# Optimization experiments

Measured on AMD Instinct MI355X. Metric: run time of the kernel, lower is better.

Reference implementation:

```python
import math
import jax
import jax.numpy as jnp
from jax import lax
import numpy as np

D_MODEL = 1024
BATCH = 2
SEQ = 8192
DEPTH = 2
DEC_BATCH = 16
DEC_SEQ = 4096

BRANCH_W = 512
N_BRANCH = 4
RWKV_HEADS = 8
RWKV_HD = 64
W_LORA = 64
A_LORA = 64
G_LORA = 128
DIFF_HEADS = 4
DIFF_HD = 64
DIFF_VD = 128
ROPE_DIM = DIFF_HD // 4
ROPE_THETA = 500000.0
Q_BLOCK = 128
FNET_GROUPS = 4
FNET_GD = BRANCH_W // FNET_GROUPS
POOL_GROUPS = 4
POOL_GD = BRANCH_W // POOL_GROUPS
POOL_WINDOWS = (2, 4, 8, 16)
D_FF = 2816
LN_EPS = 1e-5
LNX_EPS = 64e-5
RMS_EPS = 1e-5

RWKV_COLS = 3 * BRANCH_W + 2 * W_LORA + 2 * A_LORA + G_LORA
DIFF_COLS = 2 * DIFF_HEADS * 2 * DIFF_HD + DIFF_HEADS * DIFF_VD
FNET_COLS = BRANCH_W
POOL_COLS = BRANCH_W
GATE_COLS = N_BRANCH * D_MODEL
OFF_DIFF = RWKV_COLS
OFF_FNET = OFF_DIFF + DIFF_COLS
OFF_POOL = OFF_FNET + FNET_COLS
OFF_GATE = OFF_POOL + POOL_COLS
N_IN = OFF_GATE + GATE_COLS


def layer_norm(x, g=None, b=None, eps=LN_EPS):
    xf = x.astype(jnp.float32)
    mu = jnp.mean(xf, axis=-1, keepdims=True)
    var = jnp.mean(jnp.square(xf - mu), axis=-1, keepdims=True)
    y = (xf - mu) * lax.rsqrt(var + eps)
    if g is not None:
        y = y * g.astype(jnp.float32) + b.astype(jnp.float32)
    return y.astype(x.dtype)


def swiglu(h, w_in, w_out):
    u = h @ w_in
    a, b = jnp.split(u, 2, axis=-1)
    return (jax.nn.silu(a) * b) @ w_out


def centred_shift(t):
    tp = jnp.pad(t, ((0, 0), (1, 1), (0, 0)))
    return 0.5 * (tp[:, :-2] + tp[:, 2:])


def wkv7_scan(r, w, k, v, kk, a, reverse):
    B, S, H, N = r.shape
    tm = lambda t: jnp.swapaxes(t, 0, 1)

    def step(state, inp):
        r_t, w_t, k_t, v_t, kk_t, a_t = inp
        sa = jnp.einsum('bhvk,bhk->bhv', state, -kk_t)
        state = (state * w_t[:, :, None, :]
                 + sa[..., None] * (kk_t * a_t)[:, :, None, :]
                 + v_t[..., None] * k_t[:, :, None, :])
        y = jnp.einsum('bhvk,bhk->bhv', state, r_t)
        return state, y

    s0 = jnp.zeros((B, H, N, N), jnp.float32)
    _, ys = lax.scan(step, s0, (tm(r), tm(w), tm(k), tm(v), tm(kk), tm(a)), reverse=reverse)
    return tm(ys)


def rwkv7_mixer(p, mu, w0, w2, a0, a2, g2, k_k, k_a, r_k, lnx_g, lnx_b):
    dt = p.dtype
    B, S, _ = p.shape
    p = p.astype(jnp.float32)
    p = p + (centred_shift(p) - p) * mu
    sizes = (BRANCH_W, BRANCH_W, BRANCH_W, W_LORA, W_LORA, A_LORA, A_LORA)
    r, k, v, w1f, w1b, a1f, a1b, g1 = jnp.split(p, list(np.cumsum(sizes)), axis=-1)
    heads = lambda t: t.reshape(B, S, RWKV_HEADS, RWKV_HD)
    kk = heads(k * k_k)
    kk = kk / jnp.maximum(jnp.sqrt(jnp.sum(kk * kk, axis=-1, keepdims=True)), 1e-12)
    y = 0.0
    k_sum = 0.0
    for d, (w1, a1) in enumerate(((w1f, a1f), (w1b, a1b))):
        w_log = -jax.nn.softplus(-(w0[d] + jnp.tanh(w1) @ w2[d])) - 0.5
        decay = jnp.exp(-jnp.exp(w_log))
        a = jax.nn.sigmoid(a0[d] + a1 @ a2[d])
        k_d = k * (1.0 + (a - 1.0) * k_a)
        y = y + wkv7_scan(heads(r), heads(decay), heads(k_d), heads(v), kk, heads(a), reverse=(d == 1))
        k_sum = k_sum + k_d
    ym = jnp.mean(y, axis=-1, keepdims=True)
    yv = jnp.mean(jnp.square(y - ym), axis=-1, keepdims=True)
    y = ((y - ym) * lax.rsqrt(yv + LNX_EPS)).reshape(B, S, BRANCH_W) * lnx_g + lnx_b
    bonus = jnp.sum(heads(r * (0.5 * k_sum) * r_k), axis=-1, keepdims=True) * heads(v)
    y = y + bonus.reshape(B, S, BRANCH_W)
    g = jax.nn.sigmoid(g1) @ g2
    return (y * g).astype(dt)


def rope_tables(S):
    inv = ROPE_THETA ** (-jnp.arange(0, ROPE_DIM, 2, dtype=jnp.float32) / ROPE_DIM)
    ang = jnp.arange(S, dtype=jnp.float32)[:, None] * inv[None, :]
    return jnp.cos(ang), jnp.sin(ang)


def apply_partial_rope(x, cos, sin):
    half = ROPE_DIM // 2
    c = cos[None, :, None, None, :]
    s = sin[None, :, None, None, :]
    xr = x[..., :ROPE_DIM].astype(jnp.float32)
    x1, x2 = xr[..., :half], xr[..., half:]
    rot = jnp.concatenate([x1 * c - x2 * s, x1 * s + x2 * c], axis=-1).astype(x.dtype)
    return jnp.concatenate([rot, x[..., ROPE_DIM:]], axis=-1)


def diff_attention(p, lam, norm_g, lam_init):
    B, S, _ = p.shape
    H = DIFF_HEADS
    nq = H * 2 * DIFF_HD
    q = p[..., :nq].reshape(B, S, H, 2, DIFF_HD)
    k = p[..., nq:2 * nq].reshape(B, S, H, 2, DIFF_HD)
    v = p[..., 2 * nq:].reshape(B, S, H, DIFF_VD)
    cos, sin = rope_tables(S)
    q = apply_partial_rope(q, cos, sin)
    k = apply_partial_rope(k, cos, sin)
    q = q.transpose(0, 2, 3, 1, 4) * (DIFF_HD ** -0.5)
    k = k.transpose(0, 2, 3, 1, 4)
    v = v.transpose(0, 2, 1, 3)
    lf = lam.astype(jnp.float32)
    lam_full = jnp.exp(jnp.sum(lf[0] * lf[1])) - jnp.exp(jnp.sum(lf[2] * lf[3])) + lam_init
    nb = S // Q_BLOCK
    qb = q.reshape(B, H, 2, nb, Q_BLOCK, DIFF_HD).transpose(3, 0, 1, 2, 4, 5)

    def attend(qblk):
        s = jnp.einsum('bhjqd,bhjkd->bhjqk', qblk, k, preferred_element_type=jnp.float32)
        pr = jax.nn.softmax(s, axis=-1)
        a = pr[:, :, 0] - lam_full * pr[:, :, 1]
        return jnp.einsum('bhqk,bhkv->bhqv', a.astype(v.dtype), v)

    o = lax.map(attend, qb)
    o = o.transpose(1, 0, 3, 2, 4).reshape(B, S, H, DIFF_VD).astype(jnp.float32)
    o = o * lax.rsqrt(jnp.mean(o * o, axis=-1, keepdims=True) + RMS_EPS) * norm_g * (1.0 - lam_init)
    return o.reshape(B, S, H * DIFF_VD).astype(p.dtype)


def fourier_mixer(p):
    B, S, _ = p.shape
    xg = p.reshape(B, S, FNET_GROUPS, FNET_GD).astype(jnp.float32)
    f = jnp.fft.fftn(xg, axes=(1, 3), norm='ortho').real
    return f.reshape(B, S, FNET_COLS).astype(p.dtype)


def pool_mixer(p, scale):
    B, S, _ = p.shape
    xg = p.reshape(B, S, POOL_GROUPS, POOL_GD).astype(jnp.float32)
    cs = jnp.concatenate([jnp.zeros((B, 1, POOL_GROUPS, POOL_GD), jnp.float32), jnp.cumsum(xg, axis=1)], axis=1)
    half = jnp.array([w // 2 for w in POOL_WINDOWS], jnp.int32)[None, :]
    t = jnp.arange(S, dtype=jnp.int32)[:, None]
    lo = jnp.clip(t - half, 0, S)
    hi = jnp.clip(t + half, 0, S)
    gi = jnp.arange(POOL_GROUPS, dtype=jnp.int32)[None, :]
    win_sum = cs[:, hi, gi, :] - cs[:, lo, gi, :]
    count = (hi - lo).astype(jnp.float32)[None, :, :, None]
    pooled = win_sum / count - xg
    return (pooled.reshape(B, S, POOL_COLS) * scale).astype(p.dtype)


def encoder_layer(x, c, lam_init, ada_w, ada_b, ln_g, ln_b, ffa_w_in, ffa_w_out, ffb_w_in, ffb_w_out,
                  w_in, rwkv_mu, rwkv_w0, rwkv_w2, rwkv_a0, rwkv_a2, rwkv_g2, rwkv_kk, rwkv_ka, rwkv_rk,
                  rwkv_lnx_g, rwkv_lnx_b, diff_lam, diff_norm_g, pool_scale, w_branch, w_out):
    B, S, D = x.shape
    alpha = (2.0 * DEPTH) ** 0.25
    mod = (jax.nn.silu(c) @ ada_w + ada_b).reshape(B, 9, 1, D)

    def modulate(t, j):
        return layer_norm(t) * (1.0 + mod[:, 3 * j + 1]) + mod[:, 3 * j]

    def post(t, update, j):
        return layer_norm(alpha * t + (1.0 + mod[:, 3 * j + 2]) * update, ln_g[j], ln_b[j])

    x = post(x, 0.5 * swiglu(modulate(x, 0), ffa_w_in, ffa_w_out), 0)
    h = modulate(x, 1)
    p = h @ w_in
    y_rwkv = rwkv7_mixer(p[..., :OFF_DIFF], rwkv_mu, rwkv_w0, rwkv_w2, rwkv_a0, rwkv_a2, rwkv_g2,
                         rwkv_kk, rwkv_ka, rwkv_rk, rwkv_lnx_g, rwkv_lnx_b)
    y_diff = diff_attention(p[..., OFF_DIFF:OFF_FNET], diff_lam, diff_norm_g, lam_init)
    y_fnet = fourier_mixer(p[..., OFF_FNET:OFF_POOL])
    y_pool = pool_mixer(p[..., OFF_POOL:OFF_GATE], pool_scale)
    gates = jax.nn.sigmoid(p[..., OFF_GATE:].astype(jnp.float32)).astype(x.dtype).reshape(B, S, N_BRANCH, D)
    branches = jnp.stack([y_rwkv, y_diff, y_fnet, y_pool], axis=2)
    proj = jnp.einsum('bsnc,ncd->bsnd', branches, w_branch)
    merged = jnp.sum(gates * proj, axis=2)
    x = post(x, merged @ w_out, 1)
    x = post(x, 0.5 * swiglu(modulate(x, 2), ffb_w_in, ffb_w_out), 2)
    return x


def setup_inputs(seed: int = 0) -> dict:
    key = jax.random.key(seed)
    ks = jax.random.split(key, 32)
    f32 = jnp.float32
    nrm = lambda k, shape, s: jax.random.normal(k, shape, f32) * s
    beta = (8.0 * DEPTH) ** -0.25
    D = D_MODEL
    return {
        'x_prompt': nrm(ks[0], (BATCH, SEQ, D), 1.0),
        'x_sample': nrm(ks[1], (DEC_BATCH, DEC_SEQ, D), 1.0),
        'c_prompt': nrm(ks[2], (BATCH, D), 1.0),
        'c_sample': nrm(ks[3], (DEC_BATCH, D), 1.0),
        'ada_w': nrm(ks[4], (DEPTH, D, 9 * D), 0.1 * D ** -0.5),
        'ada_b': nrm(ks[5], (DEPTH, 9 * D), 0.01),
        'ln_g': 1.0 + nrm(ks[6], (DEPTH, 3, D), 0.05),
        'ln_b': nrm(ks[7], (DEPTH, 3, D), 0.02),
        'ffa_w_in': nrm(ks[8], (DEPTH, D, 2 * D_FF), D ** -0.5),
        'ffa_w_out': nrm(ks[9], (DEPTH, D_FF, D), beta * D_FF ** -0.5),
        'ffb_w_in': nrm(ks[10], (DEPTH, D, 2 * D_FF), D ** -0.5),
        'ffb_w_out': nrm(ks[11], (DEPTH, D_FF, D), beta * D_FF ** -0.5),
        'w_in': nrm(ks[12], (DEPTH, D, N_IN), D ** -0.5),
        'rwkv_mu': jax.random.uniform(ks[13], (DEPTH, RWKV_COLS), f32),
        'rwkv_w0': nrm(ks[14], (DEPTH, 2, BRANCH_W), 0.5),
        'rwkv_w2': nrm(ks[15], (DEPTH, 2, W_LORA, BRANCH_W), 0.5 * W_LORA ** -0.5),
        'rwkv_a0': nrm(ks[16], (DEPTH, 2, BRANCH_W), 0.3),
        'rwkv_a2': nrm(ks[17], (DEPTH, 2, A_LORA, BRANCH_W), 0.5 * A_LORA ** -0.5),
        'rwkv_g2': nrm(ks[18], (DEPTH, G_LORA, BRANCH_W), G_LORA ** -0.5),
        'rwkv_kk': 0.85 + nrm(ks[19], (DEPTH, BRANCH_W), 0.05),
        'rwkv_ka': 1.0 + nrm(ks[20], (DEPTH, BRANCH_W), 0.05),
        'rwkv_rk': nrm(ks[21], (DEPTH, BRANCH_W), 0.3),
        'rwkv_lnx_g': 1.0 + nrm(ks[22], (DEPTH, BRANCH_W), 0.05),
        'rwkv_lnx_b': nrm(ks[23], (DEPTH, BRANCH_W), 0.02),
        'diff_lam': nrm(ks[24], (DEPTH, 4, DIFF_HD), 0.1),
        'diff_norm_g': 1.0 + nrm(ks[25], (DEPTH, DIFF_VD), 0.05),
        'pool_scale': 1.0 + nrm(ks[26], (DEPTH, POOL_COLS), 0.1),
        'w_branch': nrm(ks[27], (DEPTH, N_BRANCH, BRANCH_W, D), BRANCH_W ** -0.5),
        'w_out': nrm(ks[28], (DEPTH, D, D), beta * D ** -0.5),
    }

# ... rest of the reference not shown
```

## Files before the change

kernel.hip:

```cpp
#include <hip/hip_runtime.h>
#include <hip/hip_cooperative_groups.h>
#include <cstdio>
#include <cstdint>
namespace cg = cooperative_groups;

typedef unsigned short bf16_t;
typedef _Float16 f16;
typedef short bf16x8 __attribute__((ext_vector_type(8)));
typedef float f32x4 __attribute__((ext_vector_type(4)));
typedef unsigned u32x4 __attribute__((ext_vector_type(4)));
typedef unsigned u32x2 __attribute__((ext_vector_type(2)));

#ifndef ONE_LAUNCH
#define ONE_LAUNCH 1
#endif
#ifndef PROBE_MASK
#define PROBE_MASK 0
#endif

constexpr int TP = 40960;
constexpr int NPASS = 2;
constexpr int NSEQ = 9;
constexpr int MT = TP / 128;
constexpr int N_IN_FULL = 8576;
constexpr float ALPHA = 1.41421356237f;

constexpr size_t OW_FA_IN = 0, OW_FA_OUT = 5767168, OW_FB_IN = 8650752, OW_FB_OUT = 14417920, OW_WIN = 17301504,
                 OW_WBR = 26083328, OW_WOUT = 28180480, OW_W2T = 29229056, OW_A2T = 29294592, OW_G2T = 29360128, WL_TOTAL = 29425664;
constexpr size_t WS_W = 0, WS_TW = 117702656, WS_MOD = 117735424, WS_HMOD = 119062528, WS_R = 202948608, WS_INVN = 1062780928, WS_CTR = 1064091648;
constexpr size_t R_RAW = 0, R_LIN = 157286400, R_WA = 188743680, R_G = 356515840, R_Q = 398458880, R_K = 440401920, R_VT = 482344960,
                 R_YFB = 524288000, R_ZC = 608174080, R_POOLP = 650117120, R_YB = 692060160, R_ACT = 0,
                 R_GATES = 0  , R_M32 = 398458880  , R_MERGED = 566231040  ;
constexpr size_t SZ512 = (size_t)TP * 512;

struct Params { const float* in[29]; float* out; unsigned char* ws; };
struct Ctx { int tid, bid, nblk, wave_s; };
__device__ __forceinline__ int tid_now(int wave_s, int z) { return wave_s * 64 + (int)__builtin_amdgcn_mbcnt_hi(~0u, __builtin_amdgcn_mbcnt_lo(~0u, (unsigned)z)); }
typedef const float* const __attribute__((address_space(4)))* ptrtab_t;
struct PV { ptrtab_t tab; float* out; unsigned char* ws;
    __device__ __forceinline__ const float* inp(int i) const { return tab[i]; } };
constexpr int NT = 512, NWV = 8;
extern __shared__ __attribute__((aligned(16))) unsigned char dyn_smem[];
constexpr int LDS_BYTES = 131072;

__device__ __forceinline__ bf16_t f2bf(float f) { unsigned u = __float_as_uint(f); u += 0x7fffu + ((u >> 16) & 1u); return (bf16_t)(u >> 16); }
__device__ __forceinline__ float bf2f(bf16_t b) { return __uint_as_float(((unsigned)b) << 16); }
__device__ __forceinline__ unsigned pack2bf(float a, float b) { unsigned r; asm("v_cvt_pk_bf16_f32 %0, %1, %2" : "=v"(r) : "v"(a), "v"(b)); return r; }
__device__ __forceinline__ float wsum(float v) {
#pragma unroll
    for (int o = 32; o > 0; o >>= 1) v += __shfl_xor(v, o);
    return v;
}
__device__ __forceinline__ float sigmoidf_(float x) { return 1.0f / (1.0f + __expf(-x)); }
template <int CTRL> __device__ __forceinline__ float dppf(float v) { return __int_as_float(__builtin_amdgcn_update_dpp(0, __float_as_int(v), CTRL, 0xF, 0xF, true)); }
__device__ __forceinline__ float red8(float v) { v += dppf<0xB1>(v); v += dppf<0x4E>(v); v += dppf<0x141>(v); return v; }

__device__ __forceinline__ int grow_of(int pass, int lt) { return lt < 8192 ? pass * 8192 + lt : 16384 + pass * 32768 + (lt - 8192); }
__device__ __forceinline__ int brow_of(int pass, int lt) { return lt < 8192 ? pass : 2 + pass * 8 + ((lt - 8192) >> 12); }
__device__ __forceinline__ int pos_of(int lt) { return lt < 8192 ? lt : ((lt - 8192) & 4095); }
__device__ __forceinline__ int seqbase_of(int sq) { return sq == 0 ? 0 : 8192 + (sq - 1) * 4096; }
__device__ __forceinline__ int seqlen_of(int sq) { return sq == 0 ? 8192 : 4096; }

__device__ __forceinline__ bf16_t* wl(const PV& P, int layer) { return (bf16_t*)(P.ws + WS_W) + (size_t)layer * WL_TOTAL; }

template <int NJ, bool SWAP>
__device__ __forceinline__ void gemm_core(const Ctx& C, f32x4 (&acc)[4][NJ], const bf16_t* __restrict__ A, int lda, const bf16_t* __restrict__ B, int ldb, int K, unsigned char* smem) {
    const int tid = C.tid & 255, lane = tid & 63, wave = tid >> 6, wm = wave >> 1, wn = wave & 1, fr = lane & 15, fq = lane >> 4;
    smem += (C.tid >> 8) * 36864;
    u32x4 ra[4], rb[NJ];
#pragma unroll
    for (int i = 0; i < 4; ++i)
#pragma unroll
        for (int j = 0; j < NJ; ++j) acc[i][j] = (f32x4){0.f, 0.f, 0.f, 0.f};
    const int lrow = tid >> 3, lkc = (tid & 7) * 8;
#pragma unroll
    for (int i = 0; i < 4; ++i) ra[i] = *(const u32x4*)(A + (size_t)(lrow + 32 * i) * lda + lkc);
// ... 207 lines not shown
            float acc[18];
#pragma unroll
            for (int b = 0; b < 18; ++b) acc[b] = 0.f;
            for (int half = 0; half < 2; ++half) {
                __syncthreads();
                for (int e = tid; e < 18 * 512; e += NT) {
                    const int b = e >> 9, kk = e & 511, k = half * 512 + kk;
                    const float cv = b < 2 ? P.inp(2)[b * 1024 + k] : P.inp(3)[(b - 2) * 1024 + k];
                    sc[e] = cv / (1.0f + __expf(-cv));
                }
                __syncthreads();
                for (int kk = ks * 64; kk < ks * 64 + 64; ++kk) {
                    const float w = aw[(size_t)(half * 512 + kk) * 9216 + n0 + nl];
#pragma unroll
                    for (int b = 0; b < 18; ++b) acc[b] += sc[b * 512 + kk] * w;
                }
            }
            __syncthreads();
#pragma unroll
            for (int b = 0; b < 18; ++b) red[(ks * 18 + b) * 64 + nl] = acc[b];
            __syncthreads();
            for (int e = tid; e < 18 * 64; e += NT) {
                const int b = e >> 6, n = e & 63;
                float s = 0.f;
#pragma unroll
                for (int k8 = 0; k8 < 8; ++k8) s += red[(k8 * 18 + b) * 64 + n];
                mod[((size_t)l * 18 + b) * 9216 + n0 + n] = s + P.inp(5)[(size_t)l * 9216 + n0 + n];
            }
        }
        __syncthreads();
    }
}

__device__ __forceinline__ void norm_phase(const Ctx& C, const PV& P, int pass, const float* lng, const float* lnb, int mod_layer, int j, bool from_input) {
    const int lane = C.tid & 63, wave = C.tid >> 6;
    bf16_t* hmod = (bf16_t*)(P.ws + WS_HMOD);
    const float* mod = (const float*)(P.ws + WS_MOD);
    const int nw = C.nblk * NWV;
    for (int lt0 = C.bid * NWV + wave; lt0 < TP; lt0 += 2 * nw) {
        f32x4 v[2][4]; int gr[2], bb[2]; bool ok[2];
#pragma unroll
        for (int u = 0; u < 2; ++u) {
            const int lt = lt0 + u * nw; ok[u] = lt < TP;
            const int ltc = ok[u] ? lt : lt0;
            gr[u] = grow_of(pass, ltc); bb[u] = brow_of(pass, ltc);
            const float* src = from_input ? (gr[u] < 16384 ? P.inp(0) + (size_t)gr[u] * 1024 : P.inp(1) + (size_t)(gr[u] - 16384) * 1024) : P.out + (size_t)gr[u] * 1024;
#pragma unroll
            for (int i = 0; i < 4; ++i) v[u][i] = *(const f32x4*)(src + i * 256 + lane * 4);
        }
        if (lng) {
            float s[2], q[2], mu[2], rs[2];
#pragma unroll
            for (int u = 0; u < 2; ++u) { s[u] = 0.f;
#pragma unroll
                for (int i = 0; i < 4; ++i) s[u] += (v[u][i][0] + v[u][i][1]) + (v[u][i][2] + v[u][i][3]); }
#pragma unroll
            for (int o = 32; o > 0; o >>= 1) { s[0] += __shfl_xor(s[0], o); s[1] += __shfl_xor(s[1], o); }
#pragma unroll
            for (int u = 0; u < 2; ++u) { mu[u] = s[u] * (1.0f / 1024.0f); q[u] = 0.f;
#pragma unroll
                for (int i = 0; i < 4; ++i) { const f32x4 dd = v[u][i] - mu[u]; q[u] += (dd[0] * dd[0] + dd[1] * dd[1]) + (dd[2] * dd[2] + dd[3] * dd[3]); } }
#pragma unroll
            for (int o = 32; o > 0; o >>= 1) { q[0] += __shfl_xor(q[0], o); q[1] += __shfl_xor(q[1], o); }
#pragma unroll
            for (int u = 0; u < 2; ++u) rs[u] = rsqrtf(q[u] * (1.0f / 1024.0f) + 1e-5f);
#pragma unroll
            for (int i = 0; i < 4; ++i) {
                const f32x4 g = *(const f32x4*)(lng + i * 256 + lane * 4), be = *(const f32x4*)(lnb + i * 256 + lane * 4);
                v[0][i] = (v[0][i] - mu[0]) * rs[0] * g + be; v[1][i] = (v[1][i] - mu[1]) * rs[1] * g + be;
            }
        }
        if (lng || from_input) {
#pragma unroll
            for (int u = 0; u < 2; ++u) if (ok[u]) {
#pragma unroll
                for (int i = 0; i < 4; ++i) *(f32x4*)(P.out + (size_t)gr[u] * 1024 + i * 256 + lane * 4) = v[u][i];
            }
        }
        if (j >= 0) {
            float s[2], q[2], mu[2], rs[2];
#pragma unroll
            for (int u = 0; u < 2; ++u) { s[u] = 0.f;
#pragma unroll
                for (int i = 0; i < 4; ++i) s[u] += (v[u][i][0] + v[u][i][1]) + (v[u][i][2] + v[u][i][3]); }
#pragma unroll
            for (int o = 32; o > 0; o >>= 1) { s[0] += __shfl_xor(s[0], o); s[1] += __shfl_xor(s[1], o); }
#pragma unroll
            for (int u = 0; u < 2; ++u) { mu[u] = s[u] * (1.0f / 1024.0f); q[u] = 0.f;
#pragma unroll
                for (int i = 0; i < 4; ++i) { const f32x4 dd = v[u][i] - mu[u]; q[u] += (dd[0] * dd[0] + dd[1] * dd[1]) + (dd[2] * dd[2] + dd[3] * dd[3]); } }
#pragma unroll
            for (int o = 32; o > 0; o >>= 1) { q[0] += __shfl_xor(q[0], o); q[1] += __shfl_xor(q[1], o); }
#pragma unroll
            for (int u = 0; u < 2; ++u) {
                rs[u] = rsqrtf(q[u] * (1.0f / 1024.0f) + 1e-5f);
                if (!ok[u]) continue;
                const float* mb = mod + ((size_t)mod_layer * 18 + bb[u]) * 9216 + (size_t)(3 * j) * 1024;
                const int lt = lt0 + u * nw;
#pragma unroll
                for (int i = 0; i < 4; ++i) {
                    const f32x4 sh = *(const f32x4*)(mb + i * 256 + lane * 4), scl = *(const f32x4*)(mb + 1024 + i * 256 + lane * 4);
                    const f32x4 hh = (v[u][i] - mu[u]) * rs[u] * (1.0f + scl) + sh;
                    u32x2 o; o.x = pack2bf(hh[0], hh[1]); o.y = pack2bf(hh[2], hh[3]);
                    *(u32x2*)(hmod + (size_t)lt * 1024 + i * 256 + lane * 4) = o;
                }
            }
        }
    }
}

__device__ __forceinline__ void ffn_up_phase(const Ctx& C, const PV& P, const bf16_t* Wt) {
    const bf16_t* hmod = (const bf16_t*)(P.ws + WS_HMOD);
    bf16_t* act = (bf16_t*)(P.ws + WS_R + R_ACT);
    int pm, pn;
    for (int it = 0; tile_order(it, C.nblk, C.bid, TP / 256, 22, pm, pn); ++it) {
        f32x4 acc[2][2][4][2];
        gemm256(C, acc, hmod, Wt, 1024, pm * 256, pn * 256);
        int z2 = 0; asm volatile("" : "+s"(z2));
        const int tid2 = tid_now(C.wave_s, z2), lane = tid2 & 63, wid = tid2 >> 6, wr = wid >> 2, wc = wid & 3, fr = lane & 15, fq = lane >> 4;
#pragma unroll
        for (int ai = 0; ai < 2; ++ai)
#pragma unroll
            for (int m = 0; m < 4; ++m) {
                const int row = pm * 256 + ai * 128 + wr * 64 + m * 16 + fr;
#pragma unroll
                for (int bj = 0; bj < 2; ++bj) {
                    const int colbase = pn * 256 + bj * 128 + wc * 32, f = (colbase >> 5) * 16 + fq * 4;
                    const f32x4 a = acc[ai][bj][m][0], bb = acc[ai][bj][m][1];
                    float o[4];
#pragma unroll
                    for (int r = 0; r < 4; ++r) o[r] = a[r] / (1.0f + __expf(-a[r])) * bb[r];
                    u32x2 w; w.x = pack2bf(o[0], o[1]); w.y = pack2bf(o[2], o[3]);
                    *(u32x2*)(act + (size_t)row * 2816 + f) = w;
                }
            }
    }
}

__device__ __forceinline__ void resid_gemm_phase(const Ctx& C, const PV& P, int pass, const bf16_t* A, int K, const bf16_t* Wt, int layer, int j, float scale) {
    const float* mod = (const float*)(P.ws + WS_MOD);
    int pm, pn;
    for (int it = 0; tile_order(it, C.nblk, C.bid, TP / 256, 4, pm, pn); ++it) {
        f32x4 acc[2][2][4][2];
        gemm256(C, acc, A, Wt, K, pm * 256, pn * 256);
        int z2 = 0; asm volatile("" : "+s"(z2));
        const int tid2 = tid_now(C.wave_s, z2), lane = tid2 & 63, wid = tid2 >> 6, wr = wid >> 2, wc = wid & 3, fr = lane & 15, fq = lane >> 4;
#pragma unroll
        for (int ai = 0; ai < 2; ++ai)
#pragma unroll
            for (int m = 0; m < 4; ++m) {
                const int lt = pm * 256 + ai * 128 + wr * 64 + m * 16 + fr;
                const int gr = grow_of(pass, lt), b = brow_of(pass, lt);
                const float* gate = mod + ((size_t)layer * 18 + b) * 9216 + (size_t)(3 * j + 2) * 1024;
#pragma unroll
                for (int bj = 0; bj < 2; ++bj)
#pragma unroll
                    for (int n = 0; n < 2; ++n) {
                        const int col = pn * 256 + bj * 128 + wc * 32 + n * 16 + fq * 4;
                        f32x4* xp = (f32x4*)(P.out + (size_t)gr * 1024 + col);
                        const f32x4 x = *xp, g = *(const f32x4*)(gate + col);
                        *xp = ALPHA * x + (1.0f + g) * scale * acc[ai][bj][m][n];
                    }
            }
    }
}

__device__ __forceinline__ void win_phase(const Ctx& C, const PV& P, int layer) {
    const bf16_t* hmod = (const bf16_t*)(P.ws + WS_HMOD);
    const bf16_t* Wt = wl(P, layer) + OW_WIN;
    unsigned char* R = P.ws + WS_R;
    f16* raw = (f16*)(R + R_RAW); bf16_t* Qb = (bf16_t*)(R + R_Q); bf16_t* Kb = (bf16_t*)(R + R_K); bf16_t* Vt = (bf16_t*)(R + R_VT);
    f16* Zc = (f16*)(R + R_ZC); f16* poolp = (f16*)(R + R_POOLP);
    typedef f16 f16x4 __attribute__((ext_vector_type(4)));
    typedef f16 f16x2 __attribute__((ext_vector_type(2)));
    int pm, pn;
    for (int it = 0; tile_order(it, C.nblk, C.bid, TP / 256, 18, pm, pn); ++it) {
        const int lt_t = pm * 256, sq = lt_t < 8192 ? 0 : 1 + ((lt_t - 8192) >> 12), lt0 = seqbase_of(sq), S = seqlen_of(sq);
        f32x4 acc[2][2][4][2];
        gemm256(C, acc, hmod, Wt, 1024, pm * 256, pn * 256);
        int z2 = 0; asm volatile("" : "+s"(z2));
        const int tid2 = tid_now(C.wave_s, z2), lane = tid2 & 63, wid = tid2 >> 6, wr = wid >> 2, wc = wid & 3, fr = lane & 15, fq = lane >> 4;
#pragma unroll
        for (int bj = 0; bj < 2; ++bj) {
            const int tn = pn * 2 + bj;
            if (tn >= 35) continue;
#pragma unroll
            for (int ai = 0; ai < 2; ++ai)
#pragma unroll
                for (int m = 0; m < 4; ++m) {
                    const int lt = pm * 256 + ai * 128 + wr * 64 + m * 16 + fr, pos = lt - lt0;
#pragma unroll
                    for (int n = 0; n < 2; ++n) {
                        const int col = tn * 128 + wc * 32 + n * 16 + fq * 4;
                        f32x4 v = acc[ai][bj][m][n];
                        if (tn < 15) {
// ... 140 lines not shown
                const int n = tn * 128 + wn * 64 + jn * 16 + fq * 4;
                typedef f16 f16x4 __attribute__((ext_vector_type(4)));
                f16x4 h;
#pragma unroll
                for (int r = 0; r < 4; ++r) {
                    float v = acc[i][jn][r];
                    if (which < 2) {
                        const float z = bias[n + r] + v;
                        v = __expf(-0.6065306597126334f * sigmoidf_(z));
                    } else if (which < 4) { v = sigmoidf_(bias[n + r] + v); }
                    h[r] = (f16)v;
                }
                *(f16x4*)(dst + (size_t)lt * 512 + n) = h;
            }
        }
    }
}

__device__ __forceinline__ void attn_items(const Ctx& C, const PV& P, int layer, int ctr_idx, unsigned char* smem) {
    unsigned char* R = P.ws + WS_R;
    const bf16_t* Qall = (const bf16_t*)(R + R_Q); const bf16_t* Kall = (const bf16_t*)(R + R_K); const bf16_t* Vall = (const bf16_t*)(R + R_VT);
    bf16_t* ydiff = (bf16_t*)(R + R_YB) + 1 * SZ512;
    const int tid = C.tid, lane = tid & 63, wave = tid >> 6, comp = wave & 1, rg = wave >> 1, fr = lane & 15, fq = lane >> 4;
    const float lam_init = layer == 0 ? 0.2f : (0.8f - 0.6f * 0.7408182206817179f);
    float lam_full;
    {
        const float* lm = P.inp(24) + (size_t)layer * 256;
        float s1 = 0.f, s2 = 0.f;
        for (int i = 0; i < 64; ++i) { s1 += lm[i] * lm[64 + i]; s2 += lm[128 + i] * lm[192 + i]; }
        lam_full = expf(s1) - expf(s2) + lam_init;
    }
    const float* normg = P.inp(25) + (size_t)layer * 128;
    unsigned* ctr = (unsigned*)(P.ws + WS_CTR) + ctr_idx;
    volatile unsigned* bc = (volatile unsigned*)(smem + 131056);
    for (;;) {
        __syncthreads();
        if (tid == 0) *bc = atomicAdd(ctr, 1u);
        __syncthreads();
        const int item = (int)*bc;
        if (item >= 1280) break;
        int sq, h, qb;
        if (item < 256) { sq = 0; h = item >> 6; qb = item & 63; } else { const int i2 = item - 256; sq = 1 + (i2 >> 7); h = (i2 >> 5) & 3; qb = i2 & 31; }
        const int lt0 = seqbase_of(sq), S = seqlen_of(sq);
        const bf16_t* Qb = Qall + (size_t)lt0 * 512; const bf16_t* Kb = Kall + (size_t)lt0 * 512; const bf16_t* Vb = Vall + (size_t)lt0 * 512 + (size_t)h * 128 * S;
        const int q0 = qb * 128 + rg * 32;
        bf16x8 bq[2][2];
#pragma unroll
        for (int qs = 0; qs < 2; ++qs)
#pragma unroll
            for (int ks = 0; ks < 2; ++ks) bq[qs][ks] = *(const bf16x8*)(Qb + ((size_t)(h * 2 + comp) * S + q0 + qs * 16 + fr) * 64 + ks * 32 + fq * 8);
        float m_run[2] = {-1e30f, -1e30f}, l_run[2] = {0.f, 0.f};
        f32x4 O[8][2];
#pragma unroll
        for (int a = 0; a < 8; ++a) { O[a][0] = (f32x4){0.f, 0.f, 0.f, 0.f}; O[a][1] = (f32x4){0.f, 0.f, 0.f, 0.f}; }
        u32x4 rk[2], rv[2];
        const int lrow = tid >> 3, lkc = (tid & 7) * 8;
#pragma unroll
        for (int i = 0; i < 2; ++i) {
            const int row = lrow + 64 * i, cm = row >> 6, key = row & 63;
            rk[i] = *(const u32x4*)(Kb + ((size_t)(h * 2 + cm) * S + key) * 64 + lkc);
            rv[i] = *(const u32x4*)(Vb + (size_t)row * S + lkc);
        }
        for (int kt0 = 0; kt0 < S; kt0 += 64) {
            __syncthreads();
#pragma unroll
            for (int i = 0; i < 2; ++i) {
                const int row = lrow + 64 * i;
// ... 113 lines not shown
    const f16x2* Zall = (const f16x2*)(R + R_ZC);
    bf16_t* yf = (bf16_t*)(R + R_YB) + 2 * SZ512;
    const float2* tw = (const float2*)(P.ws + WS_TW);
    float2* sm = (float2*)smem;
    const int tid = C.tid;
    for (int item = C.bid; item < NSEQ * 256; item += C.nblk) {
        const int sq = item >> 8, col = item & 255, g = col >> 6, cc = col & 63;
        const int lt0 = seqbase_of(sq), S = seqlen_of(sq), lg = sq == 0 ? 13 : 12;
        const f16x2* z = Zall + (size_t)lt0 * 256 + (size_t)col * S;
        __syncthreads();
        for (int s = tid; s < S; s += NT) { const f16x2 v = z[s]; sm[__brev((unsigned)s) >> (32 - lg)] = make_float2((float)v[0], (float)v[1]); }
        __syncthreads();
        for (int st = 0; st < lg; ++st) {
            const int half = 1 << st, tshift = 12 - st;
            for (int b = tid; b < (S >> 1); b += NT) {
                const int j = b & (half - 1), i0 = ((b >> st) << (st + 1)) + j, i1 = i0 + half;
                const float2 w = tw[j << tshift], u = sm[i0], x = sm[i1];
                const float2 tv = make_float2(w.x * x.x - w.y * x.y, w.x * x.y + w.y * x.x);
                sm[i0] = make_float2(u.x + tv.x, u.y + tv.y); sm[i1] = make_float2(u.x - tv.x, u.y - tv.y);
            }
            __syncthreads();
        }
        const float nrm = rsqrtf((float)S * 128.0f);
        for (int k = tid; k < S; k += NT) {
            const float2 a = sm[k], b = sm[(S - k) & (S - 1)];
            bf16_t* row = yf + (size_t)(lt0 + k) * 512 + g * 128;
            if (cc == 0) { row[0] = f2bf(0.5f * (a.x + b.x) * nrm); row[64] = f2bf(0.5f * (a.y + b.y) * nrm); }
            else { row[cc] = f2bf(a.x * nrm); row[128 - cc] = f2bf(b.x * nrm); }
        }
    }
    __syncthreads();
}

typedef float f32x2 __attribute__((ext_vector_type(2)));
template <int KT>
__device__ __forceinline__ void scan_block(const Ctx& C, const PV& P, int layer, int sq, int h, int d, int row0, unsigned char* smem) {
    constexpr int TPR = 64 / KT, ROWS = NT / TPR, CH = 16, YP = TPR / 4, NV = ROWS / 32;
    unsigned char* R = P.ws + WS_R;
    const f16* raw = (const f16*)(R + R_RAW); const f16* wa = (const f16*)(R + R_WA); f16* yfb = (f16*)(R + R_YFB);
    const float* invn = (const float*)(P.ws + WS_INVN);
    const float* mu = P.inp(13) + (size_t)layer * 1920; const float* k_k = P.inp(19) + (size_t)layer * 512; const float* k_a = P.inp(20) + (size_t)layer * 512;
    const int tid = C.tid, row = tid / TPR, q = tid % TPR;
    const int lt0 = seqbase_of(sq), S = seqlen_of(sq);
    const int ch = tid & 63, c = h * 64 + ch;
    const float mu_r = mu[c], mu_k = mu[512 + c], kkw = k_k[c], kaw = k_a[c];
    const int vr = (ROWS == 32) ? (tid & 31) : (tid & 63);
    const int vcol = 1024 + h * 64 + row0 + vr; const float mu_v = mu[vcol];
    const f16* wdec = wa + (size_t)d * SZ512; const f16* aact = wa + (size_t)(2 + d) * SZ512;
    f16* ydst = yfb + (size_t)d * SZ512;
    f32x2 s[KT / 2];
#pragma unroll
    for (int j = 0; j < KT / 2; ++j) s[j] = (f32x2){0.f, 0.f};
    f16 pr_[2][3], pk_[2][3], pa_[2], pw_[2], pv_[NV][3]; float pn_[2];
    auto prefetch = [&](int c0) {
#pragma unroll
        for (int j = 0; j < 2; ++j) {
            const int i = (tid >> 6) + 8 * j, tstep = c0 + i, t = d == 0 ? tstep : S - 1 - tstep, lt = lt0 + t;
            const int tm = t > 0 ? lt - 1 : lt, tp = t < S - 1 ? lt + 1 : lt;
            pr_[j][0] = raw[(size_t)tm * 1920 + c]; pr_[j][1] = raw[(size_t)lt * 1920 + c]; pr_[j][2] = raw[(size_t)tp * 1920 + c];
            pk_[j][0] = raw[(size_t)tm * 1920 + 512 + c]; pk_[j][1] = raw[(size_t)lt * 1920 + 512 + c]; pk_[j][2] = raw[(size_t)tp * 1920 + 512 + c];
            pa_[j] = aact[(size_t)lt * 512 + c]; pw_[j] = wdec[(size_t)lt * 512 + c]; pn_[j] = invn[(size_t)lt * 8 + h];
        }
#pragma unroll
        for (int j = 0; j < NV; ++j) {
            const int i = (ROWS == 32) ? (tid >> 5) : ((tid >> 6) + 8 * j), tstep = c0 + i, t = d == 0 ? tstep : S - 1 - tstep, lt = lt0 + t;
            const int tm = t > 0 ? lt - 1 : lt, tp = t < S - 1 ? lt + 1 : lt;
            pv_[j][0] = raw[(size_t)tm * 1920 + vcol]; pv_[j][1] = raw[(size_t)lt * 1920 + vcol]; pv_[j][2] = raw[(size_t)tp * 1920 + vcol];
// ... 175 lines not shown
    float* m32 = (float*)(R + R_M32); bf16_t* merged = (bf16_t*)(R + R_MERGED);
    const bf16_t* W = wl(P, layer) + OW_WBR;
    int pm, pn;
    for (int it = 0; tile_order(it, C.nblk, C.bid, TP / 256, 4, pm, pn); ++it) {
        for (int nb = 0; nb < 4; ++nb) {
            f32x4 acc[2][2][4][2];
            gemm256(C, acc, yb + (size_t)nb * SZ512, W + (size_t)nb * 1024 * 512, 512, pm * 256, pn * 256);
            int z2 = 0; asm volatile("" : "+s"(z2));
            const int tid2 = tid_now(C.wave_s, z2), lane = tid2 & 63, wid = tid2 >> 6, wr = wid >> 2, wc = wid & 3, fr = lane & 15, fq = lane >> 4;
#pragma unroll
            for (int ai = 0; ai < 2; ++ai)
#pragma unroll
                for (int m = 0; m < 4; ++m) {
                    const int lt = pm * 256 + ai * 128 + wr * 64 + m * 16 + fr;
#pragma unroll
                    for (int bj = 0; bj < 2; ++bj)
#pragma unroll
                        for (int n = 0; n < 2; ++n) {
                            const int col = pn * 256 + bj * 128 + wc * 32 + n * 16 + fq * 4;
                            const u32x2 gw = *(const u32x2*)(gates + (size_t)lt * 4096 + nb * 1024 + col);
                            f32x4 g; g[0] = __uint_as_float(gw.x << 16); g[1] = __uint_as_float(gw.x & 0xffff0000u); g[2] = __uint_as_float(gw.y << 16); g[3] = __uint_as_float(gw.y & 0xffff0000u);
                            f32x4 mv = g * acc[ai][bj][m][n];
                            f32x4* mp = (f32x4*)(m32 + (size_t)lt * 1024 + col);
                            if (nb > 0) mv += *mp;
                            if (nb < 3) *mp = mv;
                            else { u32x2 w; w.x = pack2bf(mv[0], mv[1]); w.y = pack2bf(mv[2], mv[3]); *(u32x2*)(merged + (size_t)lt * 1024 + col) = w; }
                        }
                    asm volatile("" ::: "memory");
                }
        }
    }
}

constexpr int PH_PER_LAYER = 15, PH_PER_PASS = 2 * PH_PER_LAYER + 1, NPHASE = 1 + NPASS * PH_PER_PASS;

__global__ void __launch_bounds__(512, 2) mk_forward(Params P0, int ph_lo, int ph_hi) {
    unsigned char* smem = dyn_smem;
    const int wave_s = __builtin_amdgcn_readfirstlane((int)threadIdx.x >> 6);
    for (int it_ = 2 * ph_lo; it_ < 2 * ph_hi; ++it_) {
        const int ph = it_ >> 1;
        if (it_ & 1) {
            if (PROBE_MASK == 0 || ph == 0) continue;
            const int r_ = (ph - 1) % PH_PER_PASS;
            if (r_ == PH_PER_PASS - 1 || !((PROBE_MASK >> (r_ % PH_PER_LAYER)) & 1)) continue;
        }
        if (it_ > 2 * ph_lo) cg::this_grid().sync();
        int z = 0; asm volatile("" : "+s"(z));
        Ctx C; C.tid = tid_now(wave_s, z); C.bid = (int)blockIdx.x + z; C.nblk = (int)gridDim.x + z; C.wave_s = wave_s;
        ptrtab_t tab = (ptrtab_t)__builtin_amdgcn_kernarg_segment_ptr();
        asm volatile("" : "+s"(tab));
        const PV P{tab, (float*)tab[29], (unsigned char*)tab[30]};
        if (ph == 0) { prep_phase(C, P, smem); continue; }
        const int q = ph - 1, pass = q / PH_PER_PASS, r = q % PH_PER_PASS;
        if (r == PH_PER_PASS - 1) { norm_phase(C, P, pass, P.inp(6) + (size_t)(1 * 3 + 2) * 1024, P.inp(7) + (size_t)(1 * 3 + 2) * 1024, 0, -1, false); continue; }
        const int layer = r / PH_PER_LAYER, lp = r % PH_PER_LAYER;
        const bf16_t* W = wl(P, layer);
        const float* lng = P.inp(6) + (size_t)layer * 3 * 1024; const float* lnb = P.inp(7) + (size_t)layer * 3 * 1024;
        unsigned char* R = P.ws + WS_R;
        switch (lp) {
            case 0:
                if (layer == 0) norm_phase(C, P, pass, nullptr, nullptr, 0, 0, true);
                else norm_phase(C, P, pass, P.inp(6) + (size_t)((layer - 1) * 3 + 2) * 1024, P.inp(7) + (size_t)((layer - 1) * 3 + 2) * 1024, layer, 0, false);
                break;
            case 1: ffn_up_phase(C, P, W + OW_FA_IN); break;
            case 2: resid_gemm_phase(C, P, pass, (const bf16_t*)(R + R_ACT), 2816, W + OW_FA_OUT, layer, 0, 0.5f); break;
            case 3: norm_phase(C, P, pass, lng, lnb, layer, 1, false); break;
            case 4: win_phase(C, P, layer); break;
            case 5: lin_pool_phase(C, P, layer); break;
            case 6: lora_phase(C, P, layer, smem); break;
            case 7:
                if (C.bid < 32) scan_block<4>(C, P, layer, 0, C.bid >> 2, (C.bid >> 1) & 1, (C.bid & 1) * 32, smem);
                else if (C.bid < 160) { const int i2 = C.bid - 32; scan_block<8>(C, P, layer, 1 + (i2 >> 4), (i2 >> 1) & 7, i2 & 1, 0, smem); }
                attn_items(C, P, layer, pass * 2 + layer, smem); fft_items(C, P, smem); break;
            case 8: finish_phase(C, P, layer); break;
            case 9: gates_phase(C, P, layer); break;
            case 10: branch_phase(C, P, layer); break;
            case 11: resid_gemm_phase(C, P, pass, (const bf16_t*)(R + R_MERGED), 1024, W + OW_WOUT, layer, 1, 1.0f); break;
            case 12: norm_phase(C, P, pass, lng + 1024, lnb + 1024, layer, 2, false); break;
            case 13: ffn_up_phase(C, P, W + OW_FB_IN); break;
            default: resid_gemm_phase(C, P, pass, (const bf16_t*)(R + R_ACT), 2816, W + OW_FB_OUT, layer, 2, 0.5f); break;
        }
    }
}

extern "C" void kernel_launch(void* const* d_in, const int* in_sizes, int n_in, void* d_out, int out_size, void* d_ws, size_t ws_size, hipStream_t stream) {
    static int grid_blocks = 0;
    if (!grid_blocks) {
        int dev = 0, cus = 0, per_cu = 0;
        (void)hipGetDevice(&dev);
        (void)hipDeviceGetAttribute(&cus, hipDeviceAttributeMultiprocessorCount, dev);
        (void)hipFuncSetAttribute((const void*)mk_forward, hipFuncAttributeMaxDynamicSharedMemorySize, LDS_BYTES);
        (void)hipOccupancyMaxActiveBlocksPerMultiprocessor(&per_cu, mk_forward, NT, LDS_BYTES);
        if (per_cu < 1) per_cu = 1;
        if (per_cu > 1) per_cu = 1;
        grid_blocks = cus * per_cu;
    }
    Params p{};
    for (int i = 0; i < 29; ++i) p.in[i] = (const float*)d_in[i];
    p.out = (float*)d_out; p.ws = (unsigned char*)d_ws;
#if ONE_LAUNCH
    int lo = 0, hi = NPHASE;
    void* args[] = {&p, &lo, &hi};
    hipError_t e = hipLaunchCooperativeKernel((void*)mk_forward, dim3(grid_blocks), dim3(NT), args, LDS_BYTES, stream);
    if (e != hipSuccess) fprintf(stderr, "cooperative launch failed: %s (grid %d)\n", hipGetErrorString(e), grid_blocks);
#else
    for (int ph = 0; ph < NPHASE; ++ph) {
        int lo = ph, hi = ph + 1;
        void* args[] = {&p, &lo, &hi};
        (void)hipLaunchCooperativeKernel((void*)mk_forward, dim3(grid_blocks), dim3(NT), args, LDS_BYTES, stream);
    }
#endif
}
```

Baseline: 24.24 ms.

## Replace grid sync with hierarchical XCD barrier and defer LayerNorm writeback into residual GEMM

Adds a two-level barrier: blocks first count per XCD, and one leader per XCD then joins a top-level counter. It replaces cooperative grid sync for every phase after the first, to cut global synchronisation latency across the many phases. Separately, norm phases no longer write the normalised x back. They store per-row mean and rstd, and the residual GEMM epilogue re-applies the LayerNorm to the raw x when it reads it, saving a full-tensor write. The custom barrier relies on spin loops with a timeout and a memset each launch, which risks subtle memory-ordering errors.

```diff
diff --git a/kernel.hip b/kernel.hip
--- a/kernel.hip
+++ b/kernel.hip
@@ -10,6 +10,7 @@
 typedef float f32x4 __attribute__((ext_vector_type(4)));
 typedef unsigned u32x4 __attribute__((ext_vector_type(4)));
 typedef unsigned u32x2 __attribute__((ext_vector_type(2)));
+typedef float f32x2 __attribute__((ext_vector_type(2)));
 
 #ifndef ONE_LAUNCH
 #define ONE_LAUNCH 1
@@ -27,7 +28,7 @@
 
 constexpr size_t OW_FA_IN = 0, OW_FA_OUT = 5767168, OW_FB_IN = 8650752, OW_FB_OUT = 14417920, OW_WIN = 17301504,
                  OW_WBR = 26083328, OW_WOUT = 28180480, OW_W2T = 29229056, OW_A2T = 29294592, OW_G2T = 29360128, WL_TOTAL = 29425664;
-constexpr size_t WS_W = 0, WS_TW = 117702656, WS_MOD = 117735424, WS_HMOD = 119062528, WS_R = 202948608, WS_INVN = 1062780928, WS_CTR = 1064091648;
+constexpr size_t WS_W = 0, WS_TW = 117702656, WS_MOD = 117735424, WS_HMOD = 119062528, WS_R = 202948608, WS_INVN = 1062780928, WS_CTR = 1064091648, WS_STATS = 1064091904, WS_BAR = 1064419584;
 constexpr size_t R_RAW = 0, R_LIN = 157286400, R_WA = 188743680, R_G = 356515840, R_Q = 398458880, R_K = 440401920, R_VT = 482344960,
                  R_YFB = 524288000, R_ZC = 608174080, R_POOLP = 650117120, R_YB = 692060160, R_ACT = 0,
                  R_GATES = 0  , R_M32 = 398458880  , R_MERGED = 566231040  ;
@@ -41,7 +42,7 @@
     __device__ __forceinline__ const float* inp(int i) const { return tab[i]; } };
 constexpr int NT = 512, NWV = 8;
 extern __shared__ __attribute__((aligned(16))) unsigned char dyn_smem[];
-constexpr int LDS_BYTES = 131072;
+constexpr int LDS_BYTES = 131072 + 64;
 
 __device__ __forceinline__ bf16_t f2bf(float f) { unsigned u = __float_as_uint(f); u += 0x7fffu + ((u >> 16) & 1u); return (bf16_t)(u >> 16); }
 __device__ __forceinline__ float bf2f(bf16_t b) { return __uint_as_float(((unsigned)b) << 16); }
@@ -315,7 +316,7 @@
     }
 }
 
-__device__ __forceinline__ void norm_phase(const Ctx& C, const PV& P, int pass, const float* lng, const float* lnb, int mod_layer, int j, bool from_input) {
+__device__ __forceinline__ void norm_phase(const Ctx& C, const PV& P, int pass, const float* lng, const float* lnb, int mod_layer, int j, bool from_input, bool write_x) {
     const int lane = C.tid & 63, wave = C.tid >> 6;
     bf16_t* hmod = (bf16_t*)(P.ws + WS_HMOD);
     const float* mod = (const float*)(P.ws + WS_MOD);
@@ -346,14 +347,17 @@
 #pragma unroll
             for (int o = 32; o > 0; o >>= 1) { q[0] += __shfl_xor(q[0], o); q[1] += __shfl_xor(q[1], o); }
 #pragma unroll
-            for (int u = 0; u < 2; ++u) rs[u] = rsqrtf(q[u] * (1.0f / 1024.0f) + 1e-5f);
+            for (int u = 0; u < 2; ++u) {
+                rs[u] = rsqrtf(q[u] * (1.0f / 1024.0f) + 1e-5f);
+                if (ok[u] && lane == 0) *(f32x2*)(P.ws + WS_STATS + (size_t)(lt0 + u * nw) * 8) = (f32x2){mu[u], rs[u]};
+            }
 #pragma unroll
             for (int i = 0; i < 4; ++i) {
                 const f32x4 g = *(const f32x4*)(lng + i * 256 + lane * 4), be = *(const f32x4*)(lnb + i * 256 + lane * 4);
                 v[0][i] = (v[0][i] - mu[0]) * rs[0] * g + be; v[1][i] = (v[1][i] - mu[1]) * rs[1] * g + be;
             }
         }
-        if (lng || from_input) {
+        if (write_x) {
 #pragma unroll
             for (int u = 0; u < 2; ++u) if (ok[u]) {
 #pragma unroll
@@ -420,7 +424,7 @@
     }
 }
 
-__device__ __forceinline__ void resid_gemm_phase(const Ctx& C, const PV& P, int pass, const bf16_t* A, int K, const bf16_t* Wt, int layer, int j, float scale) {
+__device__ __forceinline__ void resid_gemm_phase(const Ctx& C, const PV& P, int pass, const bf16_t* A, int K, const bf16_t* Wt, int layer, int j, float scale, const float* xg, const float* xb) {
     const float* mod = (const float*)(P.ws + WS_MOD);
     int pm, pn;
     for (int it = 0; tile_order(it, C.nblk, C.bid, TP / 256, 4, pm, pn); ++it) {
@@ -435,15 +439,20 @@
                 const int lt = pm * 256 + ai * 128 + wr * 64 + m * 16 + fr;
                 const int gr = grow_of(pass, lt), b = brow_of(pass, lt);
                 const float* gate = mod + ((size_t)layer * 18 + b) * 9216 + (size_t)(3 * j + 2) * 1024;
+                const float* xsrc = xg ? P.out + (size_t)gr * 1024 : (gr < 16384 ? P.inp(0) + (size_t)gr * 1024 : P.inp(1) + (size_t)(gr - 16384) * 1024);
+                f32x2 st = (f32x2){0.f, 1.f};
+                if (xg) st = *(const f32x2*)(P.ws + WS_STATS + (size_t)lt * 8);
 #pragma unroll
                 for (int bj = 0; bj < 2; ++bj)
 #pragma unroll
                     for (int n = 0; n < 2; ++n) {
                         const int col = pn * 256 + bj * 128 + wc * 32 + n * 16 + fq * 4;
-                        f32x4* xp = (f32x4*)(P.out + (size_t)gr * 1024 + col);
-                        const f32x4 x = *xp, g = *(const f32x4*)(gate + col);
-                        *xp = ALPHA * x + (1.0f + g) * scale * acc[ai][bj][m][n];
+                        f32x4 x = *(const f32x4*)(xsrc + col);
+                        if (xg) x = (x - st[0]) * st[1] * *(const f32x4*)(xg + col) + *(const f32x4*)(xb + col);
+                        const f32x4 g = *(const f32x4*)(gate + col);
+                        *(f32x4*)(P.out + (size_t)gr * 1024 + col) = ALPHA * x + (1.0f + g) * scale * acc[ai][bj][m][n];
                     }
+                asm volatile("" ::: "memory");
             }
     }
 }
@@ -650,7 +659,7 @@
     }
     const float* normg = P.inp(25) + (size_t)layer * 128;
     unsigned* ctr = (unsigned*)(P.ws + WS_CTR) + ctr_idx;
-    volatile unsigned* bc = (volatile unsigned*)(smem + 131056);
+    volatile unsigned* bc = (volatile unsigned*)(smem + 131088);
     for (;;) {
         __syncthreads();
         if (tid == 0) *bc = atomicAdd(ctr, 1u);
@@ -830,7 +839,6 @@
     __syncthreads();
 }
 
-typedef float f32x2 __attribute__((ext_vector_type(2)));
 template <int KT>
 __device__ __forceinline__ void scan_block(const Ctx& C, const PV& P, int layer, int sq, int h, int d, int row0, unsigned char* smem) {
     constexpr int TPR = 64 / KT, ROWS = NT / TPR, CH = 16, YP = TPR / 4, NV = ROWS / 32;
@@ -1072,11 +1080,78 @@
     }
 }
 
+
+#define XB_TMO      128
+#define XB_XCNT(j)  (256  + 64 * (j))
+#define XB_XSUB(j)  (1280 + 64 * (j))
+#define XB_XGEN(j)  (2304 + 64 * (j))
+#define XB_TOP      3328
+#define XB_TOPGEN   3392
+#define XCD_BAR_WORDS 3456
+#define XB_SPIN_CAP (1u << 18)
+#define LAS __attribute__((address_space(3)))
+__device__ __forceinline__ unsigned xb_ld(unsigned* p)              { return __hip_atomic_load(p, __ATOMIC_RELAXED, __HIP_MEMORY_SCOPE_AGENT); }
+__device__ __forceinline__ unsigned xb_add(unsigned* p, unsigned v) { return __hip_atomic_fetch_add(p, v, __ATOMIC_RELAXED, __HIP_MEMORY_SCOPE_AGENT); }
+__device__ __forceinline__ unsigned xb_xcc_id() { return (unsigned)__builtin_amdgcn_s_getreg((3 << 11) | 20) & 0xFu; }
+#define XB_SPIN(cond, bar) do { unsigned _sp = 0; while (cond) { __builtin_amdgcn_s_sleep(1); \
+    if ((++_sp & 255u) == 0u) { if (xb_ld(&(bar)[XB_TMO])) break; if (_sp > XB_SPIN_CAP) { atomicAdd(&(bar)[XB_TMO], 1u); break; } } } } while (0)
+struct XcdBarrier { unsigned* bar; unsigned x; volatile LAS unsigned* st; };
+__device__ __forceinline__ XcdBarrier xcd_barrier_post(unsigned* bar, volatile LAS unsigned* st) {
+    XcdBarrier b; b.bar = bar; b.x = xb_xcc_id(); b.st = st;
+    if (threadIdx.x == 0) (void)xb_add(&bar[XB_XCNT(b.x)], 1u);
+    return b;
+}
+__device__ __forceinline__ void xcd_barrier_complete(unsigned* bar, unsigned x, unsigned& nloc, unsigned& nx) {
+    const unsigned G = gridDim.x * gridDim.y * gridDim.z;
+    unsigned sum, cnt, mine, sp = 0u;
+    for (;;) {
+        sum = 0u; cnt = 0u; mine = 0u;
+#pragma unroll
+        for (unsigned j = 0; j < 16; ++j) { const unsigned c = xb_ld(&bar[XB_XCNT(j)]); sum += c; cnt += (c > 0u) ? 1u : 0u; mine = (j == x) ? c : mine; }
+        if (sum == G) break;
+        __builtin_amdgcn_s_sleep(1);
+        if ((++sp & 255u) == 0u) { if (xb_ld(&bar[XB_TMO])) break; if (sp > XB_SPIN_CAP) { atomicAdd(&bar[XB_TMO], 1u); break; } }
+    }
+    nloc = mine > 0u ? mine : 1u; nx = cnt > 0u ? cnt : 1u;
+}
+__device__ __forceinline__ void xcd_barrier(const XcdBarrier& b) {
+    asm volatile("s_waitcnt vmcnt(0)" ::: "memory");
+    __syncthreads();
+    if (threadIdx.x == 0) {
+        unsigned* bar = b.bar;
+        __builtin_amdgcn_s_waitcnt(0);
+        unsigned nloc = b.st[0], nx = b.st[1];
+        if (nloc == 0u) { xcd_barrier_complete(bar, b.x, nloc, nx); b.st[0] = nloc; b.st[1] = nx; }
+        const unsigned old = xb_add(&bar[XB_XSUB(b.x)], 1u);
+        const unsigned gen = old / nloc;
+        if (old + 1u == (gen + 1u) * nloc) {
+            __builtin_amdgcn_fence(__ATOMIC_RELEASE, "agent");
+            asm volatile("s_waitcnt vmcnt(0)" ::: "memory");
+            const unsigned og = xb_add(&bar[XB_TOP], 1u);
+            const unsigned tg = og / nx;
+            if (og + 1u == (tg + 1u) * nx) xb_add(&bar[XB_TOPGEN], 1u);
+            else XB_SPIN(xb_ld(&bar[XB_TOPGEN]) == tg, bar);
+            __builtin_amdgcn_fence(__ATOMIC_ACQUIRE, "agent");
+            xb_add(&bar[XB_XGEN(b.x)], 1u);
+            asm volatile("s_waitcnt vmcnt(0)" ::: "memory");
+        } else {
+            XB_SPIN(xb_ld(&bar[XB_XGEN(b.x)]) == gen, bar);
+            __builtin_amdgcn_fence(__ATOMIC_ACQUIRE, "agent");
+            asm volatile("s_waitcnt vmcnt(0)" ::: "memory");
+        }
+    }
+    __syncthreads();
+}
+
 constexpr int PH_PER_LAYER = 15, PH_PER_PASS = 2 * PH_PER_LAYER + 1, NPHASE = 1 + NPASS * PH_PER_PASS;
 
 __global__ void __launch_bounds__(512, 2) mk_forward(Params P0, int ph_lo, int ph_hi) {
     unsigned char* smem = dyn_smem;
     const int wave_s = __builtin_amdgcn_readfirstlane((int)threadIdx.x >> 6);
+    volatile LAS unsigned* xst = (volatile LAS unsigned*)(LAS unsigned char*)(dyn_smem + 131072);
+    if (threadIdx.x == 0) { xst[0] = 0u; xst[1] = 0u; }
+    __syncthreads();
+    const XcdBarrier xb = xcd_barrier_post((unsigned*)(P0.ws + WS_BAR), xst);
     for (int it_ = 2 * ph_lo; it_ < 2 * ph_hi; ++it_) {
         const int ph = it_ >> 1;
         if (it_ & 1) {
@@ -1084,7 +1159,7 @@
             const int r_ = (ph - 1) % PH_PER_PASS;
             if (r_ == PH_PER_PASS - 1 || !((PROBE_MASK >> (r_ % PH_PER_LAYER)) & 1)) continue;
         }
-        if (it_ > 2 * ph_lo) cg::this_grid().sync();
+        if (it_ > 2 * ph_lo) { if (it_ == 2 * ph_lo + 2) cg::this_grid().sync(); else xcd_barrier(xb); }
         int z = 0; asm volatile("" : "+s"(z));
         Ctx C; C.tid = tid_now(wave_s, z); C.bid = (int)blockIdx.x + z; C.nblk = (int)gridDim.x + z; C.wave_s = wave_s;
         ptrtab_t tab = (ptrtab_t)__builtin_amdgcn_kernarg_segment_ptr();
@@ -1092,19 +1167,20 @@
         const PV P{tab, (float*)tab[29], (unsigned char*)tab[30]};
         if (ph == 0) { prep_phase(C, P, smem); continue; }
         const int q = ph - 1, pass = q / PH_PER_PASS, r = q % PH_PER_PASS;
-        if (r == PH_PER_PASS - 1) { norm_phase(C, P, pass, P.inp(6) + (size_t)(1 * 3 + 2) * 1024, P.inp(7) + (size_t)(1 * 3 + 2) * 1024, 0, -1, false); continue; }
+        if (r == PH_PER_PASS - 1) { norm_phase(C, P, pass, P.inp(6) + (size_t)(1 * 3 + 2) * 1024, P.inp(7) + (size_t)(1 * 3 + 2) * 1024, 0, -1, false, true); continue; }
         const int layer = r / PH_PER_LAYER, lp = r % PH_PER_LAYER;
         const bf16_t* W = wl(P, layer);
         const float* lng = P.inp(6) + (size_t)layer * 3 * 1024; const float* lnb = P.inp(7) + (size_t)layer * 3 * 1024;
+        const float* lngp = P.inp(6) + (size_t)((layer > 0 ? layer - 1 : 0) * 3 + 2) * 1024; const float* lnbp = P.inp(7) + (size_t)((layer > 0 ? layer - 1 : 0) * 3 + 2) * 1024;
         unsigned char* R = P.ws + WS_R;
         switch (lp) {
             case 0:
-                if (layer == 0) norm_phase(C, P, pass, nullptr, nullptr, 0, 0, true);
-                else norm_phase(C, P, pass, P.inp(6) + (size_t)((layer - 1) * 3 + 2) * 1024, P.inp(7) + (size_t)((layer - 1) * 3 + 2) * 1024, layer, 0, false);
+                if (layer == 0) norm_phase(C, P, pass, nullptr, nullptr, 0, 0, true, false);
+                else norm_phase(C, P, pass, lngp, lnbp, layer, 0, false, false);
                 break;
             case 1: ffn_up_phase(C, P, W + OW_FA_IN); break;
-            case 2: resid_gemm_phase(C, P, pass, (const bf16_t*)(R + R_ACT), 2816, W + OW_FA_OUT, layer, 0, 0.5f); break;
-            case 3: norm_phase(C, P, pass, lng, lnb, layer, 1, false); break;
+            case 2: resid_gemm_phase(C, P, pass, (const bf16_t*)(R + R_ACT), 2816, W + OW_FA_OUT, layer, 0, 0.5f, layer == 0 ? nullptr : lngp, lnbp); break;
+            case 3: norm_phase(C, P, pass, lng, lnb, layer, 1, false, false); break;
             case 4: win_phase(C, P, layer); break;
             case 5: lin_pool_phase(C, P, layer); break;
             case 6: lora_phase(C, P, layer, smem); break;
@@ -1115,10 +1191,10 @@
             case 8: finish_phase(C, P, layer); break;
             case 9: gates_phase(C, P, layer); break;
             case 10: branch_phase(C, P, layer); break;
-            case 11: resid_gemm_phase(C, P, pass, (const bf16_t*)(R + R_MERGED), 1024, W + OW_WOUT, layer, 1, 1.0f); break;
-            case 12: norm_phase(C, P, pass, lng + 1024, lnb + 1024, layer, 2, false); break;
+            case 11: resid_gemm_phase(C, P, pass, (const bf16_t*)(R + R_MERGED), 1024, W + OW_WOUT, layer, 1, 1.0f, lng, lnb); break;
+            case 12: norm_phase(C, P, pass, lng + 1024, lnb + 1024, layer, 2, false, false); break;
             case 13: ffn_up_phase(C, P, W + OW_FB_IN); break;
-            default: resid_gemm_phase(C, P, pass, (const bf16_t*)(R + R_ACT), 2816, W + OW_FB_OUT, layer, 2, 0.5f); break;
+            default: resid_gemm_phase(C, P, pass, (const bf16_t*)(R + R_ACT), 2816, W + OW_FB_OUT, layer, 2, 0.5f, lng + 1024, lnb + 1024); break;
         }
     }
 }
@@ -1138,6 +1214,7 @@
     Params p{};
     for (int i = 0; i < 29; ++i) p.in[i] = (const float*)d_in[i];
     p.out = (float*)d_out; p.ws = (unsigned char*)d_ws;
+    (void)hipMemsetAsync((unsigned char*)d_ws + WS_BAR, 0, XCD_BAR_WORDS * 4, stream);
 #if ONE_LAUNCH
     int lo = 0, hi = NPHASE;
     void* args[] = {&p, &lo, &hi};
```

Result: faster. 22.99 ms (-5.2%).
